# Kernel optimization log

Measured on AMD Instinct MI355X. Metric: run time of the kernel, lower is better.

Reference implementation:

```python
import math
import jax, jax.numpy as jnp
from jax import lax
import numpy as np

D_MODEL = 1024
BATCH = 8
SEQ = 8192
DEPTH = 2

D_MIX = D_MODEL
S5_WIDTH = D_MIX // 4
S5_GROUP = 16
S5_GROUPS = S5_WIDTH // S5_GROUP
S5_STATE = 64
S5_MIN_DECAY = 1e-4
GLA_WIDTH = D_MIX // 2
GLA_HEADS = 4
GLA_DV = GLA_WIDTH // GLA_HEADS
GLA_DK = GLA_DV // 2
GLA_KEY_WIDTH = GLA_HEADS * GLA_DK
GLA_GATE_RANK = 16
GLA_TAU = 16.0
GLA_CHUNK = 64
LRU_WIDTH = D_MIX - S5_WIDTH - GLA_WIDTH
LRU_BLOCKS = 8
LRU_BLOCK = LRU_WIDTH // LRU_BLOCKS
LRU_CONV = 4
LRU_C = 8.0
D_FF = 4 * D_MODEL
DEEPNORM_ALPHA = (2 * DEPTH) ** 0.25
DEEPNORM_BETA = (8 * DEPTH) ** -0.25
LN_EPS = 1e-5
RMS_EPS = 1e-6
SPLIT_SIZES = (S5_WIDTH, GLA_KEY_WIDTH, GLA_KEY_WIDTH, GLA_WIDTH, GLA_WIDTH,
               GLA_GATE_RANK, LRU_WIDTH, LRU_WIDTH)
D_IN = sum(SPLIT_SIZES)


def _layer_norm(x, g, b):
    xf = x.astype(jnp.float32)
    mu = jnp.mean(xf, axis=-1, keepdims=True)
    var = jnp.mean(jnp.square(xf - mu), axis=-1, keepdims=True)
    return ((xf - mu) * lax.rsqrt(var + LN_EPS) * g + b).astype(x.dtype)


def _complex_affine_combine(e1, e2):
    ar1, ai1, br1, bi1 = e1
    ar2, ai2, br2, bi2 = e2
    ar = ar2 * ar1 - ai2 * ai1
    ai = ar2 * ai1 + ai2 * ar1
    br = ar2 * br1 - ai2 * bi1 + br2
    bi = ar2 * bi1 + ai2 * br1 + bi2
    return (ar, ai, br, bi)


def _real_affine_combine(e1, e2):
    a1, b1 = e1
    a2, b2 = e2
    return (a2 * a1, a2 * b1 + b2)


def _s5_mixer(u, lam_re, lam_im, log_dt, b_re, b_im, c_re, c_im, d_skip, w_glu):
    bsz, seq, _ = u.shape
    f32 = jnp.float32
    u = u.astype(f32)
    ug = u.reshape(bsz, seq, S5_GROUPS, S5_GROUP)
    dt = jnp.exp(log_dt.astype(f32))[:, None]
    lr = jnp.minimum(lam_re.astype(f32), -S5_MIN_DECAY)
    li = lam_im.astype(f32)
    mag = jnp.exp(lr * dt)
    a_re = mag * jnp.cos(li * dt)
    a_im = mag * jnp.sin(li * dt)
    den = lr * lr + li * li
    f_re = ((a_re - 1.0) * lr + a_im * li) / den
    f_im = (a_im * lr - (a_re - 1.0) * li) / den
    bb_re = f_re[..., None] * b_re - f_im[..., None] * b_im
    bb_im = f_re[..., None] * b_im + f_im[..., None] * b_re
    bu_re = jnp.einsum('blgc,gpc->blgp', ug, bb_re)
    bu_im = jnp.einsum('blgc,gpc->blgp', ug, bb_im)
    shape_a = (1, seq, S5_GROUPS, S5_STATE)
    a_re_t = jnp.broadcast_to(a_re, shape_a)
    a_im_t = jnp.broadcast_to(a_im, shape_a)
    _, _, h_re, h_im = lax.associative_scan(
        _complex_affine_combine, (a_re_t, a_im_t, bu_re, bu_im), axis=1)
    y = (jnp.einsum('blgp,gcp->blgc', h_re, c_re)
         - jnp.einsum('blgp,gcp->blgc', h_im, c_im))
    y = y.reshape(bsz, seq, S5_WIDTH) + d_skip * u
    y = jax.nn.gelu(y)
    return y * jax.nn.sigmoid(y @ w_glu)


def _gla_mixer(q, k, v, r, gz, w_gate_up, b_gate, norm_g):
    bsz, seq, _ = q.shape
    f32 = jnp.float32
    n_chunks = seq // GLA_CHUNK
    q, k, v, r, gz = (t.astype(f32) for t in (q, k, v, r, gz))
    g = jax.nn.log_sigmoid(gz @ w_gate_up + b_gate) / GLA_TAU

    def chunks(t, d):
        return t.reshape(bsz, n_chunks, GLA_CHUNK, GLA_HEADS, d).transpose(0, 3, 1, 2, 4)

    qc = chunks(q, GLA_DK) * (GLA_DK ** -0.5)
    kc = chunks(k, GLA_DK)
    gc = chunks(g, GLA_DK)
    vc = chunks(v, GLA_DV)
    bcum = jnp.cumsum(gc, axis=3)
    blast = bcum[:, :, :, -1:, :]
    qe = qc * jnp.exp(bcum)
    ke = kc * jnp.exp(-bcum)
    mask = jnp.tril(jnp.ones((GLA_CHUNK, GLA_CHUNK), dtype=bool))
    scores = jnp.where(mask, jnp.einsum('bhnid,bhnjd->bhnij', qe, ke), 0.0)
    o_intra = jnp.einsum('bhnij,bhnje->bhnie', scores, vc)
    kd = kc * jnp.exp(blast - bcum)
    upd = jnp.einsum('bhncd,bhnce->nbhde', kd, vc)
    decay = jnp.exp(blast[:, :, :, 0, :]).transpose(2, 0, 1, 3)

    def step(state, inp):
        dec, u = inp
        return dec[..., None] * state + u, state

    s0 = jnp.zeros((bsz, GLA_HEADS, GLA_DK, GLA_DV), f32)
    _, s_prev = lax.scan(step, s0, (decay, upd))
    o_inter = jnp.einsum('bhncd,nbhde->bhnce', qe, s_prev)
    o = (o_intra + o_inter).transpose(0, 2, 3, 1, 4).reshape(bsz, seq, GLA_HEADS, GLA_DV)
    o = o * lax.rsqrt(jnp.mean(jnp.square(o), axis=-1, keepdims=True) + RMS_EPS) * norm_g
    return o.reshape(bsz, seq, GLA_WIDTH) * jax.nn.silu(r)


def _rglru_mixer(xb, gb, conv_w, conv_b, w_r, b_r, w_i, b_i, lam):
    bsz, seq, _ = xb.shape
    f32 = jnp.float32
    xb = xb.astype(f32)
    gb = gb.astype(f32)
    xc = lax.conv_general_dilated(
        xb, conv_w.astype(f32)[:, None, :], window_strides=(1,),
        padding=((LRU_CONV - 1, 0),), dimension_numbers=('NWC', 'WIO', 'NWC'),
        feature_group_count=LRU_WIDTH) + conv_b
    xblk = xc.reshape(bsz, seq, LRU_BLOCKS, LRU_BLOCK)
    gate_r = jax.nn.sigmoid(
        jnp.einsum('blhi,hij->blhj', xblk, w_r).reshape(bsz, seq, LRU_WIDTH) + b_r)
    gate_i = jax.nn.sigmoid(
        jnp.einsum('blhi,hij->blhj', xblk, w_i).reshape(bsz, seq, LRU_WIDTH) + b_i)
    log_a = -LRU_C * gate_r * jax.nn.softplus(-lam)
    a = jnp.exp(log_a)
    bterm = jnp.sqrt(-jnp.expm1(2.0 * log_a)) * (gate_i * xc)
    _, h = lax.associative_scan(_real_affine_combine, (a, bterm), axis=1)
    return h * jax.nn.gelu(gb)


def setup_inputs(seed: int = 0) -> dict:
    key = jax.random.key(seed)
    ks = jax.random.split(key, 32)
    f32 = jnp.float32
    L = DEPTH

    def nrm(k, shape, scale):
        return scale * jax.random.normal(k, shape, f32)

    x = jax.random.normal(ks[0], (BATCH, SEQ, D_MODEL), f32)
    ln_in_g = 1.0 + nrm(ks[1], (D_MODEL,), 0.02)
    ln_in_b = nrm(ks[2], (D_MODEL,), 0.02)
    w_in = nrm(ks[3], (L, D_MODEL, D_IN), D_MODEL ** -0.5)
    s5_lambda_re = -0.5 + nrm(ks[4], (L, S5_GROUPS, S5_STATE), 0.01)
    s5_lambda_im = (jnp.pi * jnp.arange(S5_STATE, dtype=f32)[None, None, :]
                    + nrm(ks[5], (L, S5_GROUPS, S5_STATE), 0.01))
    s5_log_dt = jax.random.uniform(ks[6], (L, S5_GROUPS), f32,
                                   minval=math.log(1e-3), maxval=math.log(1e-1))
    s5_b_re = nrm(ks[7], (L, S5_GROUPS, S5_STATE, S5_GROUP), (2 * S5_GROUP) ** -0.5)
    s5_b_im = nrm(ks[8], (L, S5_GROUPS, S5_STATE, S5_GROUP), (2 * S5_GROUP) ** -0.5)
    s5_c_re = nrm(ks[9], (L, S5_GROUPS, S5_GROUP, S5_STATE), (2 * S5_STATE) ** -0.5)
    s5_c_im = nrm(ks[10], (L, S5_GROUPS, S5_GROUP, S5_STATE), (2 * S5_STATE) ** -0.5)
    s5_d = nrm(ks[11], (L, S5_WIDTH), 1.0)
    s5_w_glu = nrm(ks[12], (L, S5_WIDTH, S5_WIDTH), S5_WIDTH ** -0.5)
    gla_w_gate_up = nrm(ks[13], (L, GLA_GATE_RANK, GLA_KEY_WIDTH), GLA_GATE_RANK ** -0.5)
    gla_b_gate = nrm(ks[14], (L, GLA_KEY_WIDTH), 0.02)
    gla_norm_g = 1.0 + nrm(ks[15], (L, GLA_DV), 0.02)
    lru_conv_w = nrm(ks[16], (L, LRU_CONV, LRU_WIDTH), LRU_CONV ** -0.5)
    lru_conv_b = nrm(ks[17], (L, LRU_WIDTH), 0.02)
    lru_w_r = nrm(ks[18], (L, LRU_BLOCKS, LRU_BLOCK, LRU_BLOCK), LRU_BLOCK ** -0.5)
    lru_b_r = nrm(ks[19], (L, LRU_WIDTH), 0.02)
    lru_w_i = nrm(ks[20], (L, LRU_BLOCKS, LRU_BLOCK, LRU_BLOCK), LRU_BLOCK ** -0.5)
    lru_b_i = nrm(ks[21], (L, LRU_WIDTH), 0.02)
    u = jax.random.uniform(ks[22], (L, LRU_WIDTH), f32, minval=0.9, maxval=0.999)
    p = u ** (1.0 / LRU_C)
    lru_lambda = jnp.log(p) - jnp.log1p(-p)
    w_out = nrm(ks[23], (L, D_MIX, D_MODEL), DEEPNORM_BETA * D_MIX ** -0.5)
    ln1_g = 1.0 + nrm(ks[24], (L, D_MODEL), 0.02)
    ln1_b = nrm(ks[25], (L, D_MODEL), 0.02)
    mlp_w1 = nrm(ks[26], (L, D_MODEL, D_FF), D_MODEL ** -0.5)
    mlp_w2 = nrm(ks[27], (L, D_FF, D_MODEL), DEEPNORM_BETA * D_FF ** -0.5)
    ln2_g = 1.0 + nrm(ks[28], (L, D_MODEL), 0.02)
    ln2_b = nrm(ks[29], (L, D_MODEL), 0.02)
    return {
        'x': x, 'ln_in_g': ln_in_g, 'ln_in_b': ln_in_b, 'w_in': w_in,
        's5_lambda_re': s5_lambda_re, 's5_lambda_im': s5_lambda_im, 's5_log_dt': s5_log_dt,
        's5_b_re': s5_b_re, 's5_b_im': s5_b_im, 's5_c_re': s5_c_re, 's5_c_im': s5_c_im,
        's5_d': s5_d, 's5_w_glu': s5_w_glu,
        'gla_w_gate_up': gla_w_gate_up, 'gla_b_gate': gla_b_gate, 'gla_norm_g': gla_norm_g,
        'lru_conv_w': lru_conv_w, 'lru_conv_b': lru_conv_b, 'lru_w_r': lru_w_r,
        'lru_b_r': lru_b_r, 'lru_w_i': lru_w_i, 'lru_b_i': lru_b_i, 'lru_lambda': lru_lambda,
        'w_out': w_out, 'ln1_g': ln1_g, 'ln1_b': ln1_b,
        'mlp_w1': mlp_w1, 'mlp_w2': mlp_w2, 'ln2_g': ln2_g, 'ln2_b': ln2_b,
    }


def reference(x, ln_in_g, ln_in_b, w_in, s5_lambda_re, s5_lambda_im, s5_log_dt,
              s5_b_re, s5_b_im, s5_c_re, s5_c_im, s5_d, s5_w_glu,
              gla_w_gate_up, gla_b_gate, gla_norm_g,
              lru_conv_w, lru_conv_b, lru_w_r, lru_b_r, lru_w_i, lru_b_i, lru_lambda,
              w_out, ln1_g, ln1_b, mlp_w1, mlp_w2, ln2_g, ln2_b):
    split_points = tuple(int(s) for s in np.cumsum(SPLIT_SIZES)[:-1])
    h = _layer_norm(x, ln_in_g, ln_in_b)
    for l in range(DEPTH):
        z = h @ w_in[l]
        s5_u, g_q, g_k, g_v, g_r, g_z, lru_x, lru_g = jnp.split(z, split_points, axis=-1)
        y_s5 = _s5_mixer(s5_u, s5_lambda_re[l], s5_lambda_im[l], s5_log_dt[l],
                         s5_b_re[l], s5_b_im[l], s5_c_re[l], s5_c_im[l], s5_d[l], s5_w_glu[l])
        y_gla = _gla_mixer(g_q, g_k, g_v, g_r, g_z, gla_w_gate_up[l], gla_b_gate[l],
                           gla_norm_g[l])
        y_lru = _rglru_mixer(lru_x, lru_g, lru_conv_w[l], lru_conv_b[l], lru_w_r[l],
                             lru_b_r[l], lru_w_i[l], lru_b_i[l], lru_lambda[l])
        mix = jnp.concatenate([y_s5, y_gla, y_lru], axis=-1) @ w_out[l]
        h = _layer_norm(DEEPNORM_ALPHA * h + mix, ln1_g[l], ln1_b[l])
        ff = jnp.square(jax.nn.relu(h @ mlp_w1[l])) @ mlp_w2[l]
        h = _layer_norm(DEEPNORM_ALPHA * h + ff, ln2_g[l], ln2_b[l])
    return h
```

## Files before the change

### kernel.hip

```cpp
#include <hip/hip_runtime.h>
#include <hip/hip_cooperative_groups.h>
#include <cstdio>
#include <cstdint>
namespace cg = cooperative_groups;
#ifndef REP_GEMM
#define REP_GEMM 0
#endif
#ifndef REP_GLA
#define REP_GLA 0
#endif
#ifndef REP_S5
#define REP_S5 0
#endif
#ifndef REP_MIX
#define REP_MIX 0
#endif

#define LAS __attribute__((address_space(3)))
typedef unsigned short bf16_t;
typedef short bf16x8 __attribute__((ext_vector_type(8)));
typedef float f32x4 __attribute__((ext_vector_type(4)));
typedef float f32x2 __attribute__((ext_vector_type(2)));
typedef unsigned u32x4 __attribute__((ext_vector_type(4)));
typedef unsigned u32x2 __attribute__((ext_vector_type(2)));
// ... 116 lines not shown
        const size_t step = (size_t)16 * ldc * 2;
#pragma unroll
        for (int ai = 0; ai < 2; ++ai) {
#pragma unroll
            for (int m = 0; m < 4; ++m) {
                PG8_OPQ(p);
#pragma unroll
                for (int bj = 0; bj < 2; ++bj) { f32x4 v0 = acc[ai][bj][m][0], v1 = acc[ai][bj][m][1];
                    if (ACT == 1) {
#pragma unroll
                        for (int j = 0; j < 4; ++j) { const float a0 = fmaxf(v0[j], 0.f), a1 = fmaxf(v1[j], 0.f); v0[j] = a0 * a0; v1[j] = a1 * a1; } }
                    u32x4 w; w.x = cvt_pk_bf16(v0[0], v0[1]); w.y = cvt_pk_bf16(v0[2], v0[3]); w.z = cvt_pk_bf16(v1[0], v1[1]); w.w = cvt_pk_bf16(v1[2], v1[3]);
                    *(u32x4*)(p + bj * HALF * 2) = w; }
                p += step;
            }
            p += 4 * step;
        }
    }
};
struct EpiGlu {
    static constexpr bool PERM = true;
    const bf16_t* Y; int ldy; bf16_t* O; int ldc;
    __device__ __forceinline__ void operator()(const f32x4 (&acc)[2][2][4][2], const Unit& u, int wr, int wc, int fr, int fq) const {
        const int col0 = u.pn * BM + wc * 32 + 8 * fq;
        const char* py = (const char*)(Y + (size_t)(wr * 64 + fr) * ldy + col0);
        char* po = (char*)(O + (size_t)(wr * 64 + fr) * ldc + col0);
        const size_t sy = (size_t)16 * ldy * 2, so = (size_t)16 * ldc * 2;
#pragma unroll
        for (int ai = 0; ai < 2; ++ai) {
#pragma unroll
            for (int m = 0; m < 4; ++m) {
                PG8_OPQ(py); PG8_OPQ(po); asm volatile("" ::: "memory");
#pragma unroll
                for (int bj = 0; bj < 2; ++bj) { const f32x4 v0 = acc[ai][bj][m][0], v1 = acc[ai][bj][m][1];
                    const u32x4 yv = *(const u32x4*)(py + bj * HALF * 2);
                    u32x4 w;
                    w.x = cvt_pk_bf16(bflo_(yv.x) * __builtin_amdgcn_rcpf(1.f + __expf(-v0[0])), bfhi_(yv.x) * __builtin_amdgcn_rcpf(1.f + __expf(-v0[1])));
                    w.y = cvt_pk_bf16(bflo_(yv.y) * __builtin_amdgcn_rcpf(1.f + __expf(-v0[2])), bfhi_(yv.y) * __builtin_amdgcn_rcpf(1.f + __expf(-v0[3])));
                    w.z = cvt_pk_bf16(bflo_(yv.z) * __builtin_amdgcn_rcpf(1.f + __expf(-v1[0])), bfhi_(yv.z) * __builtin_amdgcn_rcpf(1.f + __expf(-v1[1])));
                    w.w = cvt_pk_bf16(bflo_(yv.w) * __builtin_amdgcn_rcpf(1.f + __expf(-v1[2])), bfhi_(yv.w) * __builtin_amdgcn_rcpf(1.f + __expf(-v1[3])));
                    *(u32x4*)(po + bj * HALF * 2) = w; }
                py += sy; po += so;
            }
            py += 4 * sy; po += 4 * so;
        }
    }
};
struct EpiRes {
    static constexpr bool PERM = true;
    bf16_t* HB; int ldc; float alpha;
    __device__ __forceinline__ void operator()(const f32x4 (&acc)[2][2][4][2], const Unit& u, int wr, int wc, int fr, int fq) const {
        char* p = (char*)(HB + (size_t)(wr * 64 + fr) * ldc + u.pn * BM + wc * 32 + 8 * fq);
        const size_t step = (size_t)16 * ldc * 2;
#pragma unroll
        for (int ai = 0; ai < 2; ++ai) {
#pragma unroll
            for (int m = 0; m < 4; ++m) {
                PG8_OPQ(p);
#pragma unroll
                for (int bj = 0; bj < 2; ++bj) { const f32x4 v0 = acc[ai][bj][m][0], v1 = acc[ai][bj][m][1];
                    const u32x4 h = *(const u32x4*)(p + bj * HALF * 2);
                    u32x4 w;
                    w.x = cvt_pk_bf16(bflo_(h.x) * alpha + v0[0], bfhi_(h.x) * alpha + v0[1]); w.y = cvt_pk_bf16(bflo_(h.y) * alpha + v0[2], bfhi_(h.y) * alpha + v0[3]);
                    w.z = cvt_pk_bf16(bflo_(h.z) * alpha + v1[0], bfhi_(h.z) * alpha + v1[1]); w.w = cvt_pk_bf16(bflo_(h.w) * alpha + v1[2], bfhi_(h.w) * alpha + v1[3]);
                    *(u32x4*)(p + bj * HALF * 2) = w; }
                p += step;
            }
            p += 4 * step;
        }
    }
};
}

constexpr int M_TOK = 65536, DM = 1024, DIN = 2320, DINP = 2560, DFF = 4096, NPANEL = 256, NLAYER = 2;
constexpr int C_S5U = 0, C_Q = 256, C_K = 512, C_V = 768, C_R = 1280, C_LX = 1792, C_LG = 2048, C_GZ = 2304, NZ_MAIN = 2304;
constexpr int ZROWB = DINP * 2;
constexpr float ALPHA = 1.4142135623730951f;
constexpr float LN_EPS = 1e-5f;
constexpr size_t MiB = 1u << 20;
constexpr size_t WS_WIN = 2 * MiB, WS_WOUT = 12 * MiB, WS_W1 = 16 * MiB, WS_W2 = 32 * MiB, WS_WGLU = 48 * MiB;
constexpr size_t WS_LRUW = 48 * MiB + 512 * 1024, WS_S5A = 49 * MiB, WS_S5M = 50 * MiB, WS_S5W = 56 * MiB;
constexpr size_t WS_LRUA = 58 * MiB, WS_LRUB = 58 * MiB + 256 * 1024, WS_S5H = 59 * MiB, WS_GLAD = 61 * MiB, WS_GLAS = 64 * MiB;
constexpr size_t WS_HB = 96 * MiB, WS_PANEL = 224 * MiB, PANEL_BYTES = 2 * MiB;
constexpr size_t WS_LRUAB = 736 * MiB, WS_LRUC = 800 * MiB, WS_GLAP = 808 * MiB, WS_GLAE = 936 * MiB, WS_END = 937 * MiB;
constexpr size_t P_Z = 0, P_MIX = 1310720, P_YS5 = 1310720 + 524288, P_HID = 0;
constexpr int LDS_BYTES = 147456;
constexpr int LDS_TA = 131072, LDS_TB = 131072 + 2048, LDS_XB = 131072 + 8192;

struct Args { const float* in[30]; float* out; unsigned char* ws; };
typedef const Args __attribute__((address_space(4))) CArgs;
__device__ __forceinline__ CArgs* kargs() { CArgs* p = (CArgs*)__builtin_amdgcn_kernarg_segment_ptr(); asm volatile("" : "+s"(p)); return p; }

__device__ __forceinline__ unsigned pk2(float lo, float hi) { unsigned r; asm("v_cvt_pk_bf16_f32 %0, %1, %2" : "=v"(r) : "v"(lo), "v"(hi)); return r; }
__device__ __forceinline__ unsigned f2bf(float f) { return pk2(f, f) & 0xffffu; }
__device__ __forceinline__ float bflo(unsigned w) { return __uint_as_float(w << 16); }
__device__ __forceinline__ float bfhi(unsigned w) { return __uint_as_float(w & 0xffff0000u); }
__device__ __forceinline__ float bf1(bf16_t v) { return __uint_as_float(((unsigned)v) << 16); }
__device__ __forceinline__ float sigmoidf_(float x) { return __builtin_amdgcn_rcpf(1.f + __expf(-x)); }
__device__ __forceinline__ float gelu_tanh(float x) { const float u = 0.7978845608028654f * (x + 0.044715f * x * x * x); return x * __builtin_amdgcn_rcpf(1.f + __expf(-2.f * u)); }
__device__ __forceinline__ void lds_fence() { asm volatile("s_waitcnt lgkmcnt(0)" ::: "memory"); }
__device__ __forceinline__ void block_fence() { __builtin_amdgcn_fence(__ATOMIC_RELEASE, "workgroup"); __syncthreads(); __builtin_amdgcn_fence(__ATOMIC_ACQUIRE, "workgroup"); }
__device__ __forceinline__ float wave_sum(float v) {
#pragma unroll
    for (int o = 1; o < 64; o <<= 1) v += __shfl_xor(v, o);
    return v;
}
__device__ __forceinline__ f32x4 mfma16(bf16x8 a, bf16x8 b, f32x4 c) { return __builtin_amdgcn_mfma_f32_16x16x32_bf16(a, b, c, 0, 0, 0); }

template <bool WIN_PERM = false  >
__device__ __forceinline__ void transpose_item(const float* W, int K, int N, int Npad, bf16_t* WT, LAS float* scr, int item, int lane) {
    const int nblk = Npad / 32, kb = item / nblk, nb = item % nblk, k0 = 64 * kb, n0 = 32 * nb;
    const int nn = n0 + (lane & 31);
    const int sc = !WIN_PERM ? nn : (nn < 1792 ? nn : (nn < 2304 ? nn + 16 : nn - 512));
#pragma unroll 8
    for (int i = 0; i < 32; ++i) { const int kk = 2 * i + (lane >> 5); scr[kk * 33 + (lane & 31)] = (nn < N) ? W[(size_t)(k0 + kk) * N + sc] : 0.f; }
    lds_fence();
    const int c = lane & 7;
#pragma unroll
    for (int j = 0; j < 4; ++j) { const int n = (lane >> 3) + 8 * j; const LAS float* s = scr + (8 * c) * 33 + n;
        u32x4 o; o.x = pk2(s[0 * 33], s[1 * 33]); o.y = pk2(s[2 * 33], s[3 * 33]); o.z = pk2(s[4 * 33], s[5 * 33]); o.w = pk2(s[6 * 33], s[7 * 33]);
        *(u32x4*)(WT + (size_t)(n0 + n) * K + k0 + 8 * c) = o; }
    lds_fence();
}
__device__ __forceinline__ void s5_pow(float lrdt, float rev1, float n, float& pr, float& pi) {
    const float mag = __expf(n * lrdt);
    const float r = n * rev1, rr = __builtin_fmaf(n, rev1, -r);
    const float fr_ = (r - rintf(r)) + rr;
    pr = mag * __builtin_amdgcn_cosf(fr_); pi = mag * __builtin_amdgcn_sinf(fr_);
}
struct S5Lane { float lrdt, rev1, fre, fim; };
__device__ __forceinline__ S5Lane s5_lane(CArgs& a, int l, int g, int p) {
    S5Lane s;
    const float dt = expf(a.in[6][l * 16 + g]);
    const float lr = fminf(a.in[4][(l * 16 + g) * 64 + p], -1e-4f), li = a.in[5][(l * 16 + g) * 64 + p];
    s.lrdt = lr * dt; const float ang = li * dt; s.rev1 = ang * 0.15915494309189535f;
    float ar, ai; s5_pow(s.lrdt, s.rev1, 1.f, ar, ai);
    const float den = lr * lr + li * li;
    s.fre = ((ar - 1.f) * lr + ai * li) / den; s.fim = (ai * lr - (ar - 1.f) * li) / den;
    return s;
}
__device__ __forceinline__ void s5_prep_k(CArgs& a, unsigned char* ws, LAS float* scr, int l, int g, int d, int lane) {
    const int p = lane; const S5Lane s = s5_lane(a, l, g, p);
    float pr, pi; s5_pow(s.lrdt, s.rev1, (float)d, pr, pi);
    const float* bre = a.in[7] + ((size_t)(l * 16 + g) * 64 + p) * 16; const float* bim = a.in[8] + ((size_t)(l * 16 + g) * 64 + p) * 16;
    const float* cre = a.in[9] + (size_t)(l * 16 + g) * 16 * 64 + p; const float* cim = a.in[10] + (size_t)(l * 16 + g) * 16 * 64 + p;
    for (int c = 0; c < 16; ++c) {
        const float cr = cre[c * 64], ci = cim[c * 64];
        scr[(0 * 16 + c) * 65 + p] = cr * pr - ci * pi; scr[(1 * 16 + c) * 65 + p] = cr * pi + ci * pr;
        const float br = bre[c], bi = bim[c];
        scr[(2 * 16 + c) * 65 + p] = s.fre * br - s.fim * bi; scr[(3 * 16 + c) * 65 + p] = s.fre * bi + s.fim * br;
    }
    lds_fence();
    bf16_t* Mg = (bf16_t*)(ws + WS_S5M) + (size_t)(l * 16 + g) * 64 * 192;
    for (int q = 0; q < 4; ++q) {
        const int idx = lane + 64 * q, co = idx >> 4, ci = idx & 15;
        float v = 0.f;
        for (int pp = 0; pp < 64; ++pp) v += scr[(0 * 16 + co) * 65 + pp] * scr[(2 * 16 + ci) * 65 + pp] - scr[(1 * 16 + co) * 65 + pp] * scr[(3 * 16 + ci) * 65 + pp];
        const bf16_t vb = (bf16_t)f2bf(v);
        for (int to = d; to < 4; ++to) {
            Mg[(size_t)(to * 16 + co) * 192 + (to - d) * 16 + ci] = vb;
            if (d > 0) Mg[(size_t)((to - d) * 16 + co) * 192 + to * 16 + ci] = 0;
        }
    }
    lds_fence();
}
__device__ __forceinline__ void s5_prep_vw(CArgs& a, unsigned char* ws, int l, int g, int lane) {
    const int p = lane; const S5Lane s = s5_lane(a, l, g, p);
// ... 325 lines not shown
    unsigned char* YS5 = ws + WS_PANEL + (size_t)panel * PANEL_BYTES + P_YS5;
    for (int gi = 0; gi < 2; ++gi) {
        const int g = 2 * wave + gi;
        const bf16_t* Wg = (const bf16_t*)(ws + WS_S5W) + (size_t)(l * 16 + g) * 128 * 64;
        const bf16_t* Mg = (const bf16_t*)(ws + WS_S5M) + (size_t)(l * 16 + g) * 64 * 192;
        bf16x8 wf[8][2];
#pragma unroll
        for (int mt = 0; mt < 8; ++mt)
#pragma unroll
            for (int ks = 0; ks < 2; ++ks) wf[mt][ks] = *(const bf16x8*)(Wg + (size_t)(16 * mt + fr) * 64 + 32 * ks + 8 * fq);
        bf16x8 mf[4][4];
        f32x4 dsk = (f32x4){0.f, 0.f, 0.f, 0.f};
        if (PASS == 2) {
#pragma unroll
            for (int mt = 0; mt < 4; ++mt)
#pragma unroll
                for (int ks = 0; ks < 4; ++ks) mf[mt][ks] = *(const bf16x8*)(Mg + (size_t)(16 * mt + fr) * 192 + 64 + 32 * ks + 8 * fq);
            dsk = *(const f32x4*)(a.in[11] + l * 256 + g * 16 + 4 * fq);
        }
        const float* Ap = (const float*)(ws + WS_S5A) + ((size_t)(l * 16 + g) * 64 + lane) * 4;
        const float a4r = Ap[0], a4i = Ap[1];
        float* Hg = (float*)(ws + WS_S5H) + ((size_t)panel * 16 + g) * 128 + 2 * lane;
        float Hr = 0.f, Hi = 0.f;
        if (PASS == 2) { Hr = Hg[0]; Hi = Hg[1]; }
#pragma unroll 1
        for (int nt = 0; nt < 4; ++nt) {
            bf16x8 xf[2];
#pragma unroll
            for (int ks = 0; ks < 2; ++ks) xf[ks] = *(const bf16x8*)(Zp + (size_t)(64 * nt + 4 * fr + 2 * ks + (fq >> 1)) * ZROWB + (C_S5U + g * 16 + (fq & 1) * 8) * 2);
#pragma unroll
            for (int mt = 0; mt < 8; ++mt) {
                f32x4 acc = mfma16(wf[mt][0], xf[0], (f32x4){0.f, 0.f, 0.f, 0.f});
                acc = mfma16(wf[mt][1], xf[1], acc);
                *(LAS f32x4*)(hl + fr * 128 + 16 * mt + 4 * fq) = acc;
            }
            lds_fence();
            for (int j = 0; j < 16; ++j) {
                if (PASS == 2) *(LAS unsigned*)(xh + j * 128 + 2 * lane) = pk2(Hr, Hi);
                const f32x2 lc = *(LAS f32x2*)(hl + j * 128 + 2 * lane);
                const float nr = a4r * Hr - a4i * Hi + lc.x, ni = a4r * Hi + a4i * Hr + lc.y;
                Hr = nr; Hi = ni;
            }
            lds_fence();
            if (PASS == 2) {
                bf16x8 xhf[4];
#pragma unroll
                for (int k4 = 0; k4 < 4; ++k4) xhf[k4] = *(const LAS bf16x8*)(xh + fr * 128 + 32 * k4 + 8 * fq);
#pragma unroll
                for (int mt = 0; mt < 4; ++mt) {
                    f32x4 acc = (f32x4){0.f, 0.f, 0.f, 0.f};
#pragma unroll
                    for (int ks = 0; ks < 2; ++ks) if (2 * ks <= mt) acc = mfma16(*(const bf16x8*)(Mg + (size_t)(16 * mt + fr) * 192 + 32 * ks + 8 * fq), xf[ks], acc);
#pragma unroll
                    for (int k4 = 0; k4 < 4; ++k4) acc = mfma16(mf[mt][k4], xhf[k4], acc);
                    const int tok = (16 * nt + fr) * 4 + mt, ch = g * 16 + 4 * fq;
                    const u32x2 uv = *(const u32x2*)(Zp + (size_t)tok * ZROWB + (C_S5U + ch) * 2);
                    const float y0 = gelu_tanh(acc[0] + dsk[0] * bflo(uv.x)), y1 = gelu_tanh(acc[1] + dsk[1] * bfhi(uv.x));
                    const float y2 = gelu_tanh(acc[2] + dsk[2] * bflo(uv.y)), y3 = gelu_tanh(acc[3] + dsk[3] * bfhi(uv.y));
                    u32x2 w; w.x = pk2(y0, y1); w.y = pk2(y2, y3);
                    *(u32x2*)(YS5 + (size_t)tok * 512 + ch * 2) = w;
                }
            }
            lds_fence();
        }
        if (PASS == 1) { Hg[0] = Hr; Hg[1] = Hi; }
    }
}

constexpr int GL_QE = 0, GL_KE = 9216, GL_KDT = 18432, GL_VT = 27648, GL_SC = 46080, GL_ST = 55296, GL_GP = 73728, GL_SS = 75776, GL_DK = 76288, GL_X = 77824;
constexpr int GXS = 68;
constexpr int GRS = 144;
template <int PASS>
__device__ __forceinline__ void gla_pass(CArgs& a, LAS unsigned char* lds, int l, int panel) {
    int tid = threadIdx.x; asm volatile("" : "+v"(tid));
    const int lane = tid & 63, wave = tid >> 6;
    unsigned char* ws = a.ws;
    const int fr = lane & 15, fq = lane >> 4;
    const int d_ = lane, tq = wave;
    const int e_ = tid & 127, tq4 = tid >> 7;
    const int wq = wave & 3, wh = wave >> 2;
    const unsigned char* Zp = ws + WS_PANEL + (size_t)panel * PANEL_BYTES + P_Z;
    unsigned char* MIX = ws + WS_PANEL + (size_t)panel * PANEL_BYTES + P_MIX;
    LAS float* GP = (LAS float*)(lds + GL_GP); LAS float* SS = (LAS float*)(lds + GL_SS); LAS float* DK = (LAS float*)(lds + GL_DK);
    u32x4 pgz[2]; bf16_t pq[8], pk[8]; unsigned pv[8]; u32x2 pr[4]; u32x4 ppk[4]; float pet = 0.f;
#define GLA_LOAD(it_) do { const int h_ = (it_) >> 2, row0_ = ((it_) & 3) * 64; \
        if (PASS == 1) { _Pragma("unroll") for (int i = 0; i < 2; ++i) { pgz[i] = (u32x4){0u, 0u, 0u, 0u}; if (fq < 2) pgz[i] = *(const u32x4*)(Zp + (size_t)(row0_ + 16 * (2 * wh + i) + fr) * ZROWB + (C_GZ + 8 * fq) * 2); } } \
        else { const u32x4* pp_ = (const u32x4*)(ws + WS_GLAP + (((size_t)panel * 16 + (it_)) * 8 + tq) * 4096) + d_; ppk[0] = pp_[0]; ppk[1] = pp_[64]; ppk[2] = pp_[128]; ppk[3] = pp_[192]; \
               pet = ((const float*)(ws + WS_GLAE))[((size_t)panel * 16 + (it_)) * 64 + d_]; } \
        _Pragma("unroll") for (int i = 0; i < 8; ++i) { const unsigned char* zr = Zp + (size_t)(row0_ + tq * 8 + i) * ZROWB; \
            if (PASS == 2) pq[i] = *(const bf16_t*)(zr + (C_Q + h_ * 64 + d_) * 2); else pk[i] = *(const bf16_t*)(zr + (C_K + h_ * 64 + d_) * 2); } \
        _Pragma("unroll") for (int i = 0; i < 8; ++i) { \
            const unsigned short v0 = *(const bf16_t*)(Zp + (size_t)(row0_ + tq4 * 16 + 2 * i) * ZROWB + (C_V + h_ * 128 + e_) * 2); \
            const unsigned short v1 = *(const bf16_t*)(Zp + (size_t)(row0_ + tq4 * 16 + 2 * i + 1) * ZROWB + (C_V + h_ * 128 + e_) * 2); \
            pv[i] = (unsigned)v0 | ((unsigned)v1 << 16); } \
        if (PASS == 2) { _Pragma("unroll") for (int k = 0; k < 4; ++k) pr[k] = *(const u32x2*)(Zp + (size_t)(row0_ + 16 * wq + fr) * ZROWB + (C_R + h_ * 128 + 16 * (wh * 4 + k) + 4 * fq) * 2); } } while (0)
    GLA_LOAD(0);
    float bg = 0.f; f32x4 st[4]; float dprod = 1.f;
#pragma unroll
    for (int k = 0; k < 4; ++k) st[k] = (f32x4){0.f, 0.f, 0.f, 0.f};
    float* Sg = (float*)(ws + WS_GLAS) + ((size_t)panel * 4) * 8192;
    bf16x8 wfr = (bf16x8){0, 0, 0, 0, 0, 0, 0, 0};
#define GLA_WFRAG(h_) do { u32x4 w_ = (u32x4){0u, 0u, 0u, 0u}; if (fq < 2) { const float* wp_ = a.in[13] + (size_t)(l * 16 + 8 * fq) * 256 + (h_) * 64 + 16 * wq + fr; \
        w_.x = pk2(wp_[0], wp_[256]); w_.y = pk2(wp_[512], wp_[768]); w_.z = pk2(wp_[1024], wp_[1280]); w_.w = pk2(wp_[1536], wp_[1792]); } wfr = __builtin_bit_cast(bf16x8, w_); } while (0)
#define GLA_XTILE(g0_, g1_) do { const f32x4 x0_ = mfma16(wfr, __builtin_bit_cast(bf16x8, g0_), (f32x4){0.f, 0.f, 0.f, 0.f}), x1_ = mfma16(wfr, __builtin_bit_cast(bf16x8, g1_), (f32x4){0.f, 0.f, 0.f, 0.f}); \
        *(LAS f32x4*)(lds + GL_X + ((16 * (2 * wh) + fr) * GXS + 16 * wq + 4 * fq) * 4) = x0_; *(LAS f32x4*)(lds + GL_X + ((16 * (2 * wh + 1) + fr) * GXS + 16 * wq + 4 * fq) * 4) = x1_; } while (0)
    if (PASS == 1) { GLA_WFRAG(0); GLA_XTILE(pgz[0], pgz[1]); }
    __syncthreads();
#pragma unroll 1
    for (int it = 0; it < 16; ++it) {
        const int h = it >> 2, c = it & 3, row0 = c * 64;
        if (c == 0) {
            bg = a.in[14][l * 256 + h * 64 + d_];
            Sg = (float*)(ws + WS_GLAS) + ((size_t)panel * 4 + h) * 8192;
#pragma unroll
            for (int k = 0; k < 4; ++k) {
                const int et = wh * 4 + k;
#pragma unroll
                for (int r = 0; r < 4; ++r) {
                    const int e = 16 * et + 4 * fq + r, d = 16 * wq + fr;
                    if (PASS == 2) { const float v = Sg[e * 64 + d]; st[k][r] = v; *(LAS bf16_t*)(lds + GL_ST + e * GRS + d * 2) = (bf16_t)f2bf(v); }
                    else st[k][r] = 0.f;
                }
            }
            dprod = 1.f;
        }
        float qv[8], kv[8]; unsigned vpk[8]; u32x2 rvv[4];
#pragma unroll
        for (int i = 0; i < 8; ++i) { qv[i] = (PASS == 2) ? bf1(pq[i]) : 0.f; kv[i] = (PASS == 1) ? bf1(pk[i]) : 0.f; vpk[i] = pv[i]; }
        u32x4 cpk[4]; cpk[0] = ppk[0]; cpk[1] = ppk[1]; cpk[2] = ppk[2]; cpk[3] = ppk[3]; const float cet = pet;
#pragma unroll
        for (int k = 0; k < 4; ++k) rvv[k] = pr[k];
        if (it + 1 < 16) GLA_LOAD(it + 1);
        if (PASS == 1) {
            float gl[8];
#pragma unroll
            for (int i = 0; i < 8; ++i) {
                const float x = bg + *(const LAS float*)(lds + GL_X + ((tq * 8 + i) * GXS + d_) * 4);
                const float ls = fminf(x, 0.f) - __logf(1.f + __expf(-fabsf(x)));
                gl[i] = ls * 0.0625f + (i ? gl[i - 1] : 0.f);
            }
            GP[tq * 64 + d_] = gl[7];
            __syncthreads();
            float off = 0.f, tot = 0.f;
#pragma unroll
            for (int k = 0; k < 8; ++k) { const float v = GP[k * 64 + d_]; tot += v; if (k < tq) off += v; }
            const float etot = __expf(tot);
            float eb[8]; unsigned kk[8];
#pragma unroll
            for (int i = 0; i < 8; ++i) { eb[i] = __expf(off + gl[i]); const float ke = kv[i] * __builtin_amdgcn_rcpf(eb[i]); kk[i] = pk2(ke, ke * etot); }
            { u32x4 w; w.x = (kk[0] >> 16) | (kk[1] & 0xffff0000u); w.y = (kk[2] >> 16) | (kk[3] & 0xffff0000u); w.z = (kk[4] >> 16) | (kk[5] & 0xffff0000u); w.w = (kk[6] >> 16) | (kk[7] & 0xffff0000u);
              *(LAS u32x4*)(lds + GL_KDT + d_ * GRS + tq * 16) = w; }
            if (tq == 0) { DK[d_] = etot; ((float*)(ws + WS_GLAE))[((size_t)panel * 16 + it) * 64 + d_] = etot; }
            u32x4* pp = (u32x4*)(ws + WS_GLAP + (((size_t)panel * 16 + it) * 8 + tq) * 4096) + d_;
            pp[0] = (u32x4){__float_as_uint(eb[0]), __float_as_uint(eb[1]), __float_as_uint(eb[2]), __float_as_uint(eb[3])};
            pp[64] = (u32x4){__float_as_uint(eb[4]), __float_as_uint(eb[5]), __float_as_uint(eb[6]), __float_as_uint(eb[7])};
            pp[128] = (u32x4){kk[0], kk[1], kk[2], kk[3]}; pp[192] = (u32x4){kk[4], kk[5], kk[6], kk[7]};
        } else {
#pragma unroll
            for (int i = 0; i < 8; ++i) {
                const float eb = __uint_as_float(cpk[i >> 2][i & 3]); const unsigned kk = cpk[2 + (i >> 2)][i & 3];
                *(LAS bf16_t*)(lds + GL_QE + (tq * 8 + i) * GRS + d_ * 2) = (bf16_t)f2bf(qv[i] * 0.125f * eb);
                *(LAS bf16_t*)(lds + GL_KE + (tq * 8 + i) * GRS + d_ * 2) = (bf16_t)(kk & 0xffffu);
            }
            { u32x4 w; w.x = (cpk[2][0] >> 16) | (cpk[2][1] & 0xffff0000u); w.y = (cpk[2][2] >> 16) | (cpk[2][3] & 0xffff0000u); w.z = (cpk[3][0] >> 16) | (cpk[3][1] & 0xffff0000u); w.w = (cpk[3][2] >> 16) | (cpk[3][3] & 0xffff0000u);
              *(LAS u32x4*)(lds + GL_KDT + d_ * GRS + tq * 16) = w; }
            if (tq == 0) DK[d_] = cet;
        }
        { u32x4 w0, w1; w0.x = vpk[0]; w0.y = vpk[1]; w0.z = vpk[2]; w0.w = vpk[3]; w1.x = vpk[4]; w1.y = vpk[5]; w1.z = vpk[6]; w1.w = vpk[7];
          *(LAS u32x4*)(lds + GL_VT + e_ * GRS + tq4 * 32) = w0; *(LAS u32x4*)(lds + GL_VT + e_ * GRS + tq4 * 32 + 16) = w1; }
        __syncthreads();
        f32x4 o[4];
        if (PASS == 2) {
#pragma unroll
            for (int jj = 0; jj < 2; ++jj) {
                const int jt = 2 * wh + jj;
                f32x4 acc = (f32x4){0.f, 0.f, 0.f, 0.f};
#pragma unroll
                for (int ks = 0; ks < 2; ++ks) acc = mfma16(*(const LAS bf16x8*)(lds + GL_KE + (16 * jt + fr) * GRS + (32 * ks + 8 * fq) * 2),
                                                            *(const LAS bf16x8*)(lds + GL_QE + (16 * wq + fr) * GRS + (32 * ks + 8 * fq) * 2), acc);
                const int i = 16 * wq + fr, j0 = 16 * jt + 4 * fq;
                u32x2 w; w.x = pk2(j0 <= i ? acc[0] : 0.f, j0 + 1 <= i ? acc[1] : 0.f); w.y = pk2(j0 + 2 <= i ? acc[2] : 0.f, j0 + 3 <= i ? acc[3] : 0.f);
                *(LAS u32x2*)(lds + GL_SC + i * GRS + j0 * 2) = w;
            }
            __syncthreads();
            float ss = 0.f;
#pragma unroll
            for (int k = 0; k < 4; ++k) {
                const int et = wh * 4 + k;
                f32x4 acc = (f32x4){0.f, 0.f, 0.f, 0.f};
#pragma unroll
                for (int ks = 0; ks < 2; ++ks) {
                    if (ks == 0 || wq >= 2) acc = mfma16(*(const LAS bf16x8*)(lds + GL_VT + (16 * et + fr) * GRS + (32 * ks + 8 * fq) * 2),
                                                         *(const LAS bf16x8*)(lds + GL_SC + (16 * wq + fr) * GRS + (32 * ks + 8 * fq) * 2), acc);
                }
#pragma unroll
                for (int ks = 0; ks < 2; ++ks) acc = mfma16(*(const LAS bf16x8*)(lds + GL_ST + (16 * et + fr) * GRS + (32 * ks + 8 * fq) * 2),
                                                            *(const LAS bf16x8*)(lds + GL_QE + (16 * wq + fr) * GRS + (32 * ks + 8 * fq) * 2), acc);
                o[k] = acc; ss += (acc[0] * acc[0] + acc[1] * acc[1]) + (acc[2] * acc[2] + acc[3] * acc[3]);
            }
            ss += __shfl_xor(ss, 16); ss += __shfl_xor(ss, 32);
            if (fq == 0) SS[(16 * wq + fr) * 2 + wh] = ss;
        }
        {
            const float dk = DK[16 * wq + fr];
            dprod *= dk;
#pragma unroll
            for (int k = 0; k < 4; ++k) {
                const int et = wh * 4 + k;
                f32x4 acc = st[k] * dk;
#pragma unroll
                for (int ks = 0; ks < 2; ++ks) acc = mfma16(*(const LAS bf16x8*)(lds + GL_VT + (16 * et + fr) * GRS + (32 * ks + 8 * fq) * 2),
                                                            *(const LAS bf16x8*)(lds + GL_KDT + (16 * wq + fr) * GRS + (32 * ks + 8 * fq) * 2), acc);
                st[k] = acc;
            }
        }
        if (PASS == 1 && it + 1 < 16) {
            if (c == 3) GLA_WFRAG(h + 1);
            GLA_XTILE(pgz[0], pgz[1]);
        }
        __syncthreads();
        if (PASS == 2) {
            const int i = 16 * wq + fr;
            const float rs = rsqrtf((SS[i * 2] + SS[i * 2 + 1]) * (1.f / 128.f) + 1e-6f);
#pragma unroll
            for (int k = 0; k < 4; ++k) {
                const int e0 = 16 * (wh * 4 + k) + 4 * fq;
                const f32x4 ng = *(const f32x4*)(a.in[15] + l * 128 + e0);
                const u32x2 rv = rvv[k];
                const float r0 = bflo(rv.x), r1 = bfhi(rv.x), r2 = bflo(rv.y), r3 = bfhi(rv.y);
                u32x2 w; w.x = pk2(o[k][0] * rs * ng[0] * r0 * sigmoidf_(r0), o[k][1] * rs * ng[1] * r1 * sigmoidf_(r1));
                w.y = pk2(o[k][2] * rs * ng[2] * r2 * sigmoidf_(r2), o[k][3] * rs * ng[3] * r3 * sigmoidf_(r3));
                *(u32x2*)(MIX + (size_t)(row0 + i) * 2048 + (256 + h * 128 + e0) * 2) = w;
                { const unsigned s01 = pk2(st[k][0], st[k][1]), s23 = pk2(st[k][2], st[k][3]);
                  *(LAS bf16_t*)(lds + GL_ST + (e0 + 0) * GRS + (16 * wq + fr) * 2) = (bf16_t)(s01 & 0xffffu); *(LAS bf16_t*)(lds + GL_ST + (e0 + 1) * GRS + (16 * wq + fr) * 2) = (bf16_t)(s01 >> 16);
                  *(LAS bf16_t*)(lds + GL_ST + (e0 + 2) * GRS + (16 * wq + fr) * 2) = (bf16_t)(s23 & 0xffffu); *(LAS bf16_t*)(lds + GL_ST + (e0 + 3) * GRS + (16 * wq + fr) * 2) = (bf16_t)(s23 >> 16); }
            }
        }
        if (c == 3) {
            if (PASS == 1) {
#pragma unroll
                for (int k = 0; k < 4; ++k)
#pragma unroll
                    for (int r = 0; r < 4; ++r) Sg[(16 * (wh * 4 + k) + 4 * fq + r) * 64 + 16 * wq + fr] = st[k][r];
                if (wh == 0 && fq == 0) ((float*)(ws + WS_GLAD))[((size_t)panel * 4 + h) * 64 + 16 * wq + fr] = dprod;
            }
            __syncthreads();
        }
    }
#undef GLA_LOAD
#undef GLA_WFRAG
#undef GLA_XTILE
}

__device__ __forceinline__ void scan_phase(CArgs& a, int l) {
    int tid = threadIdx.x; asm volatile("" : "+v"(tid));
    unsigned char* ws = a.ws;
    const int gt = blockIdx.x * 512 + tid;
    for (int idx = gt; idx < 8 * 32768; idx += 131072) {
        const int b = idx >> 15, r = idx & 32767, hh = r >> 13, d = r & 63;
        float* S = (float*)(ws + WS_GLAS) + (size_t)(b * 32) * 32768 + r;
        const float* D = (const float*)(ws + WS_GLAD) + (size_t)(b * 32) * 256 + hh * 64 + d;
        float loc[32], dec[32];
#pragma unroll
        for (int s = 0; s < 32; ++s) { loc[s] = S[(size_t)s * 32768]; dec[s] = D[(size_t)s * 256]; }
        float run = 0.f;
#pragma unroll
        for (int s = 0; s < 32; ++s) { S[(size_t)s * 32768] = run; run = dec[s] * run + loc[s]; }
    }
    if (gt < 2048) {
        const int b = gt >> 8, ch = gt & 255;
        float* B = (float*)(ws + WS_LRUB) + (size_t)(b * 32) * 256 + ch; const float* A = (const float*)(ws + WS_LRUA) + (size_t)(b * 32) * 256 + ch;
        float run = 0.f;
        for (int s = 0; s < 32; ++s) { const float loc = B[s * 256], dec = A[s * 256]; B[s * 256] = run; run = dec * run + loc; }
    } else if (gt >= 4096 && gt < 4096 + 8192) {
        const int q = gt - 4096, b = q >> 10, g = (q >> 6) & 15, p = q & 63;
        const float* Ap = (const float*)(ws + WS_S5A) + ((size_t)(l * 16 + g) * 64 + p) * 4;
        const float ar = Ap[2], ai = Ap[3];
        float* H = (float*)(ws + WS_S5H) + ((size_t)(b * 32) * 16 + g) * 128 + 2 * p;
        float rr = 0.f, ri = 0.f;
        for (int s = 0; s < 32; ++s) { const float lr = H[(size_t)s * 2048], li = H[(size_t)s * 2048 + 1]; H[(size_t)s * 2048] = rr; H[(size_t)s * 2048 + 1] = ri;
            const float nr = ar * rr - ai * ri + lr, ni = ar * ri + ai * rr + li; rr = nr; ri = ni; }
    }
}

#define XB_TMO      128
#define XB_XCNT(j)  (256  + 64 * (j))
#define XB_XSUB(j)  (1280 + 64 * (j))
#define XB_XGEN(j)  (2304 + 64 * (j))
#define XB_TOP      3328
#define XB_TOPGEN   3392
#define XCD_BAR_WORDS 3456
#define XB_SPIN_CAP (1u << 18)

__device__ __forceinline__ unsigned xb_ld(unsigned* p)              { return __hip_atomic_load(p, __ATOMIC_RELAXED, __HIP_MEMORY_SCOPE_AGENT); }
__device__ __forceinline__ unsigned xb_add(unsigned* p, unsigned v) { return __hip_atomic_fetch_add(p, v, __ATOMIC_RELAXED, __HIP_MEMORY_SCOPE_AGENT); }
__device__ __forceinline__ unsigned xb_xcc_id() { return (unsigned)__builtin_amdgcn_s_getreg((3 << 11) | 20) & 0xFu; }
#define XB_SPIN(cond, bar) do { unsigned _sp = 0; while (cond) { __builtin_amdgcn_s_sleep(1); \
    if ((++_sp & 255u) == 0u) { if (xb_ld(&(bar)[XB_TMO])) break; if (_sp > XB_SPIN_CAP) { atomicAdd(&(bar)[XB_TMO], 1u); break; } } } } while (0)

// ... 201 lines not shown
```

Baseline: 4.436 ms.

## Recompute GLA decay gates in pass 2 instead of round-tripping through workspace

Pass 1 used to write per-chunk decay factors and decayed keys (eb, kk, etot) to global workspace, and pass 2 read them back. Now both passes recompute the gate projection, log-sigmoid cumsum and exponentials from the Z panel, which removes that global buffer and its traffic. V loading also changes to 32-bit loads of two adjacent columns, repacked with v_perm into the transposed LDS layout. The trade is extra exp/log math, extra MFMAs and gate loads in pass 2, in exchange for less global memory traffic and a smaller workspace.

After: 4.212 ms. 1.05x faster.

```diff
diff --git a/kernel.hip b/kernel.hip
--- a/kernel.hip
+++ b/kernel.hip
@@ -222,7 +222,7 @@
 constexpr size_t WS_LRUW = 48 * MiB + 512 * 1024, WS_S5A = 49 * MiB, WS_S5M = 50 * MiB, WS_S5W = 56 * MiB;
 constexpr size_t WS_LRUA = 58 * MiB, WS_LRUB = 58 * MiB + 256 * 1024, WS_S5H = 59 * MiB, WS_GLAD = 61 * MiB, WS_GLAS = 64 * MiB;
 constexpr size_t WS_HB = 96 * MiB, WS_PANEL = 224 * MiB, PANEL_BYTES = 2 * MiB;
-constexpr size_t WS_LRUAB = 736 * MiB, WS_LRUC = 800 * MiB, WS_GLAP = 808 * MiB, WS_GLAE = 936 * MiB, WS_END = 937 * MiB;
+constexpr size_t WS_LRUAB = 736 * MiB, WS_LRUC = 800 * MiB, WS_END = 808 * MiB;
 constexpr size_t P_Z = 0, P_MIX = 1310720, P_YS5 = 1310720 + 524288, P_HID = 0;
 constexpr int LDS_BYTES = 147456;
 constexpr int LDS_TA = 131072, LDS_TB = 131072 + 2048, LDS_XB = 131072 + 8192;
@@ -714,17 +714,12 @@
     const unsigned char* Zp = ws + WS_PANEL + (size_t)panel * PANEL_BYTES + P_Z;
     unsigned char* MIX = ws + WS_PANEL + (size_t)panel * PANEL_BYTES + P_MIX;
     LAS float* GP = (LAS float*)(lds + GL_GP); LAS float* SS = (LAS float*)(lds + GL_SS); LAS float* DK = (LAS float*)(lds + GL_DK);
-    u32x4 pgz[2]; bf16_t pq[8], pk[8]; unsigned pv[8]; u32x2 pr[4]; u32x4 ppk[4]; float pet = 0.f;
+    u32x4 pgz[2]; bf16_t pq[8], pk[8]; unsigned pv[8]; u32x2 pr[4];
 #define GLA_LOAD(it_) do { const int h_ = (it_) >> 2, row0_ = ((it_) & 3) * 64; \
-        if (PASS == 1) { _Pragma("unroll") for (int i = 0; i < 2; ++i) { pgz[i] = (u32x4){0u, 0u, 0u, 0u}; if (fq < 2) pgz[i] = *(const u32x4*)(Zp + (size_t)(row0_ + 16 * (2 * wh + i) + fr) * ZROWB + (C_GZ + 8 * fq) * 2); } } \
-        else { const u32x4* pp_ = (const u32x4*)(ws + WS_GLAP + (((size_t)panel * 16 + (it_)) * 8 + tq) * 4096) + d_; ppk[0] = pp_[0]; ppk[1] = pp_[64]; ppk[2] = pp_[128]; ppk[3] = pp_[192]; \
-               pet = ((const float*)(ws + WS_GLAE))[((size_t)panel * 16 + (it_)) * 64 + d_]; } \
+        _Pragma("unroll") for (int i = 0; i < 2; ++i) { pgz[i] = (u32x4){0u, 0u, 0u, 0u}; if (fq < 2) pgz[i] = *(const u32x4*)(Zp + (size_t)(row0_ + 16 * (2 * wh + i) + fr) * ZROWB + (C_GZ + 8 * fq) * 2); } \
         _Pragma("unroll") for (int i = 0; i < 8; ++i) { const unsigned char* zr = Zp + (size_t)(row0_ + tq * 8 + i) * ZROWB; \
-            if (PASS == 2) pq[i] = *(const bf16_t*)(zr + (C_Q + h_ * 64 + d_) * 2); else pk[i] = *(const bf16_t*)(zr + (C_K + h_ * 64 + d_) * 2); } \
-        _Pragma("unroll") for (int i = 0; i < 8; ++i) { \
-            const unsigned short v0 = *(const bf16_t*)(Zp + (size_t)(row0_ + tq4 * 16 + 2 * i) * ZROWB + (C_V + h_ * 128 + e_) * 2); \
-            const unsigned short v1 = *(const bf16_t*)(Zp + (size_t)(row0_ + tq4 * 16 + 2 * i + 1) * ZROWB + (C_V + h_ * 128 + e_) * 2); \
-            pv[i] = (unsigned)v0 | ((unsigned)v1 << 16); } \
+            if (PASS == 2) pq[i] = *(const bf16_t*)(zr + (C_Q + h_ * 64 + d_) * 2); pk[i] = *(const bf16_t*)(zr + (C_K + h_ * 64 + d_) * 2); } \
+        _Pragma("unroll") for (int i = 0; i < 8; ++i) pv[i] = *(const unsigned*)(Zp + (size_t)(row0_ + tq * 8 + i) * ZROWB + (C_V + h_ * 128 + 2 * d_) * 2); \
         if (PASS == 2) { _Pragma("unroll") for (int k = 0; k < 4; ++k) pr[k] = *(const u32x2*)(Zp + (size_t)(row0_ + 16 * wq + fr) * ZROWB + (C_R + h_ * 128 + 16 * (wh * 4 + k) + 4 * fq) * 2); } } while (0)
     GLA_LOAD(0);
     float bg = 0.f; f32x4 st[4]; float dprod = 1.f;
@@ -736,7 +731,8 @@
         w_.x = pk2(wp_[0], wp_[256]); w_.y = pk2(wp_[512], wp_[768]); w_.z = pk2(wp_[1024], wp_[1280]); w_.w = pk2(wp_[1536], wp_[1792]); } wfr = __builtin_bit_cast(bf16x8, w_); } while (0)
 #define GLA_XTILE(g0_, g1_) do { const f32x4 x0_ = mfma16(wfr, __builtin_bit_cast(bf16x8, g0_), (f32x4){0.f, 0.f, 0.f, 0.f}), x1_ = mfma16(wfr, __builtin_bit_cast(bf16x8, g1_), (f32x4){0.f, 0.f, 0.f, 0.f}); \
         *(LAS f32x4*)(lds + GL_X + ((16 * (2 * wh) + fr) * GXS + 16 * wq + 4 * fq) * 4) = x0_; *(LAS f32x4*)(lds + GL_X + ((16 * (2 * wh + 1) + fr) * GXS + 16 * wq + 4 * fq) * 4) = x1_; } while (0)
-    if (PASS == 1) { GLA_WFRAG(0); GLA_XTILE(pgz[0], pgz[1]); }
+    GLA_WFRAG(0);
+    GLA_XTILE(pgz[0], pgz[1]);
     __syncthreads();
 #pragma unroll 1
     for (int it = 0; it < 16; ++it) {
@@ -758,48 +754,42 @@
         }
         float qv[8], kv[8]; unsigned vpk[8]; u32x2 rvv[4];
 #pragma unroll
-        for (int i = 0; i < 8; ++i) { qv[i] = (PASS == 2) ? bf1(pq[i]) : 0.f; kv[i] = (PASS == 1) ? bf1(pk[i]) : 0.f; vpk[i] = pv[i]; }
-        u32x4 cpk[4]; cpk[0] = ppk[0]; cpk[1] = ppk[1]; cpk[2] = ppk[2]; cpk[3] = ppk[3]; const float cet = pet;
+        for (int i = 0; i < 8; ++i) { qv[i] = (PASS == 2) ? bf1(pq[i]) : 0.f; kv[i] = bf1(pk[i]); vpk[i] = pv[i]; }
 #pragma unroll
         for (int k = 0; k < 4; ++k) rvv[k] = pr[k];
         if (it + 1 < 16) GLA_LOAD(it + 1);
-        if (PASS == 1) {
-            float gl[8];
-#pragma unroll
-            for (int i = 0; i < 8; ++i) {
-                const float x = bg + *(const LAS float*)(lds + GL_X + ((tq * 8 + i) * GXS + d_) * 4);
-                const float ls = fminf(x, 0.f) - __logf(1.f + __expf(-fabsf(x)));
-                gl[i] = ls * 0.0625f + (i ? gl[i - 1] : 0.f);
-            }
-            GP[tq * 64 + d_] = gl[7];
-            __syncthreads();
-            float off = 0.f, tot = 0.f;
-#pragma unroll
-            for (int k = 0; k < 8; ++k) { const float v = GP[k * 64 + d_]; tot += v; if (k < tq) off += v; }
-            const float etot = __expf(tot);
-            float eb[8]; unsigned kk[8];
-#pragma unroll
-            for (int i = 0; i < 8; ++i) { eb[i] = __expf(off + gl[i]); const float ke = kv[i] * __builtin_amdgcn_rcpf(eb[i]); kk[i] = pk2(ke, ke * etot); }
-            { u32x4 w; w.x = (kk[0] >> 16) | (kk[1] & 0xffff0000u); w.y = (kk[2] >> 16) | (kk[3] & 0xffff0000u); w.z = (kk[4] >> 16) | (kk[5] & 0xffff0000u); w.w = (kk[6] >> 16) | (kk[7] & 0xffff0000u);
-              *(LAS u32x4*)(lds + GL_KDT + d_ * GRS + tq * 16) = w; }
-            if (tq == 0) { DK[d_] = etot; ((float*)(ws + WS_GLAE))[((size_t)panel * 16 + it) * 64 + d_] = etot; }
-            u32x4* pp = (u32x4*)(ws + WS_GLAP + (((size_t)panel * 16 + it) * 8 + tq) * 4096) + d_;
-            pp[0] = (u32x4){__float_as_uint(eb[0]), __float_as_uint(eb[1]), __float_as_uint(eb[2]), __float_as_uint(eb[3])};
-            pp[64] = (u32x4){__float_as_uint(eb[4]), __float_as_uint(eb[5]), __float_as_uint(eb[6]), __float_as_uint(eb[7])};
-            pp[128] = (u32x4){kk[0], kk[1], kk[2], kk[3]}; pp[192] = (u32x4){kk[4], kk[5], kk[6], kk[7]};
-        } else {
-#pragma unroll
-            for (int i = 0; i < 8; ++i) {
-                const float eb = __uint_as_float(cpk[i >> 2][i & 3]); const unsigned kk = cpk[2 + (i >> 2)][i & 3];
-                *(LAS bf16_t*)(lds + GL_QE + (tq * 8 + i) * GRS + d_ * 2) = (bf16_t)f2bf(qv[i] * 0.125f * eb);
-                *(LAS bf16_t*)(lds + GL_KE + (tq * 8 + i) * GRS + d_ * 2) = (bf16_t)(kk & 0xffffu);
-            }
-            { u32x4 w; w.x = (cpk[2][0] >> 16) | (cpk[2][1] & 0xffff0000u); w.y = (cpk[2][2] >> 16) | (cpk[2][3] & 0xffff0000u); w.z = (cpk[3][0] >> 16) | (cpk[3][1] & 0xffff0000u); w.w = (cpk[3][2] >> 16) | (cpk[3][3] & 0xffff0000u);
-              *(LAS u32x4*)(lds + GL_KDT + d_ * GRS + tq * 16) = w; }
-            if (tq == 0) DK[d_] = cet;
-        }
-        { u32x4 w0, w1; w0.x = vpk[0]; w0.y = vpk[1]; w0.z = vpk[2]; w0.w = vpk[3]; w1.x = vpk[4]; w1.y = vpk[5]; w1.z = vpk[6]; w1.w = vpk[7];
-          *(LAS u32x4*)(lds + GL_VT + e_ * GRS + tq4 * 32) = w0; *(LAS u32x4*)(lds + GL_VT + e_ * GRS + tq4 * 32 + 16) = w1; }
+        float gl[8];
+#pragma unroll
+        for (int i = 0; i < 8; ++i) {
+            const float x = bg + *(const LAS float*)(lds + GL_X + ((tq * 8 + i) * GXS + d_) * 4);
+            const float ls = fminf(x, 0.f) - __logf(1.f + __expf(-fabsf(x)));
+            gl[i] = ls * 0.0625f + (i ? gl[i - 1] : 0.f);
+        }
+        GP[tq * 64 + d_] = gl[7];
+        __syncthreads();
+        float off = 0.f, tot = 0.f;
+#pragma unroll
+        for (int k = 0; k < 8; ++k) { const float v = GP[k * 64 + d_]; tot += v; if (k < tq) off += v; }
+        float kd[8];
+#pragma unroll
+        for (int i = 0; i < 8; ++i) {
+            const float bc = off + gl[i];
+            if (PASS == 2) {
+                const float eb = __expf(bc);
+                const unsigned qk = pk2(qv[i] * 0.125f * eb, kv[i] * __builtin_amdgcn_rcpf(eb));
+                *(LAS bf16_t*)(lds + GL_QE + (tq * 8 + i) * GRS + d_ * 2) = (bf16_t)(qk & 0xffffu);
+                *(LAS bf16_t*)(lds + GL_KE + (tq * 8 + i) * GRS + d_ * 2) = (bf16_t)(qk >> 16);
+            }
+            kd[i] = kv[i] * __expf(tot - bc);
+        }
+        { u32x4 w; w.x = pk2(kd[0], kd[1]); w.y = pk2(kd[2], kd[3]); w.z = pk2(kd[4], kd[5]); w.w = pk2(kd[6], kd[7]);
+          *(LAS u32x4*)(lds + GL_KDT + d_ * GRS + tq * 16) = w; }
+        if (tq == 0) DK[d_] = __expf(tot);
+        {
+            u32x4 w0, w1;
+            w0.x = __builtin_amdgcn_perm(vpk[1], vpk[0], 0x05040100u); w0.y = __builtin_amdgcn_perm(vpk[3], vpk[2], 0x05040100u); w0.z = __builtin_amdgcn_perm(vpk[5], vpk[4], 0x05040100u); w0.w = __builtin_amdgcn_perm(vpk[7], vpk[6], 0x05040100u);
+            w1.x = __builtin_amdgcn_perm(vpk[1], vpk[0], 0x07060302u); w1.y = __builtin_amdgcn_perm(vpk[3], vpk[2], 0x07060302u); w1.z = __builtin_amdgcn_perm(vpk[5], vpk[4], 0x07060302u); w1.w = __builtin_amdgcn_perm(vpk[7], vpk[6], 0x07060302u);
+            *(LAS u32x4*)(lds + GL_VT + (2 * d_) * GRS + tq * 16) = w0; *(LAS u32x4*)(lds + GL_VT + (2 * d_ + 1) * GRS + tq * 16) = w1; }
         __syncthreads();
         f32x4 o[4];
         if (PASS == 2) {
@@ -846,7 +836,7 @@
                 st[k] = acc;
             }
         }
-        if (PASS == 1 && it + 1 < 16) {
+        if (it + 1 < 16) {
             if (c == 3) GLA_WFRAG(h + 1);
             GLA_XTILE(pgz[0], pgz[1]);
         }
```
